# Kernel optimization log

Measured on AMD Instinct MI355X. Metric: run time of the kernel, lower is better.

Reference implementation:

```python
import jax, jax.numpy as jnp
from jax import lax
import numpy as np

D_MODEL = 1024
BATCH = 16
SEQ = 256
DEPTH = 4
DEC_BATCH = 2
DEC_SEQ = 2048
PAST_LEN = 256

GRID_W = 64
EPS = 1e-6
NEG_INF = -1e30
NA_HEADS = 8
NA_HEAD_DIM = 64
NA_WIDTH = NA_HEADS * NA_HEAD_DIM
NA_WIN_H = 8
NA_WIN_W = 16
NA_BAND_W = 2 * NA_WIN_W
LRU_WIDTH = 512
LRU_BLOCKS = 8
LRU_BLOCK = LRU_WIDTH // LRU_BLOCKS
LRU_CONV = 4
LRU_C = 8.0
CONV_WIDTH = 512
CONV_K = 3
SPLIT_SIZES = (NA_WIDTH,) * 4 + (LRU_WIDTH,) * 2 + (CONV_WIDTH,) * 4 + (D_MODEL,) * 3
IN_COLS = sum(SPLIT_SIZES)
SPLIT_IDX = tuple(np.cumsum(SPLIT_SIZES)[:-1].tolist())


def _rmsnorm(x, g):
    x32 = x.astype(jnp.float32)
    y = x32 * lax.rsqrt(jnp.mean(x32 * x32, axis=-1, keepdims=True) + EPS)
    return y.astype(x.dtype) * g


def _dwconv(x, w, left, right):
    K = w.shape[0]
    L = x.shape[1]
    xp = jnp.pad(x, ((0, 0), (left, right), (0, 0)))
    y = w[0] * xp[:, 0:L]
    for j in range(1, K):
        y = y + w[j] * xp[:, j:j + L]
    return y


def _lin_combine(e1, e2):
    a1, b1 = e1
    a2, b2 = e2
    return a1 * a2, a2 * b1 + b2


def _rglru(u, wa, ba, wx, bx, lam, h0, reverse):
    bsz, L, W = u.shape
    ub = u.reshape(bsz, L, LRU_BLOCKS, LRU_BLOCK)
    r = jax.nn.sigmoid(jnp.einsum('blnj,njk->blnk', ub, wa).reshape(bsz, L, W) + ba)
    i = jax.nn.sigmoid(jnp.einsum('blnj,njk->blnk', ub, wx).reshape(bsz, L, W) + bx)
    log_a = (-LRU_C * r.astype(jnp.float32)) * jax.nn.softplus(-lam.astype(jnp.float32))
    a = jnp.exp(log_a)
    b = jnp.sqrt(-jnp.expm1(2.0 * log_a)) * (i * u).astype(jnp.float32)
    a_cum, h = lax.associative_scan(_lin_combine, (a, b), axis=1, reverse=reverse)
    if h0 is not None:
        h = h + a_cum * h0.astype(jnp.float32)[:, None, :]
    h_last = h[:, 0] if reverse else h[:, -1]
    return h.astype(u.dtype), h_last.astype(u.dtype)


def _context_attention(q, k, v):
    s = jnp.einsum('bqhd,bkhd->bhqk', q, k).astype(jnp.float32) * (NA_HEAD_DIM ** -0.5)
    p = jax.nn.softmax(s, axis=-1).astype(v.dtype)
    o = jnp.einsum('bhqk,bkhd->bqhd', p, v)
    return o.reshape(q.shape[0], q.shape[1], NA_WIDTH)


def _neighbourhood_attention(q, k, v, ctx_k, ctx_v, rpb):
    bsz, L, H, Dh = q.shape
    rows = L // GRID_W
    kh = min(NA_WIN_H, rows)
    kw, kb = NA_WIN_W, NA_BAND_W
    ncb = GRID_W // kw
    r = np.arange(rows)
    row_idx = np.clip(r - kh // 2, 0, rows - kh)[:, None] + np.arange(kh)[None, :]
    win_start = np.clip(np.arange(GRID_W) - kw // 2, 0, GRID_W - kw)
    q_col = (np.arange(ncb) * kw)[:, None] + np.arange(kw)[None, :]
    band_idx = np.clip(np.arange(ncb) * kw - kw // 2, 0, GRID_W - kb)[:, None] + np.arange(kb)[None, :]
    qs = win_start[q_col][:, :, None]
    col_valid = (band_idx[:, None, :] >= qs) & (band_idx[:, None, :] < qs + kw)
    row_off = row_idx - r[:, None] + NA_WIN_H - 1
    col_off = np.clip(band_idx[:, None, :] - q_col[:, :, None], 1 - kw, kw - 1) + kw - 1
    bias = rpb[:, row_off[:, None, None, :, None], col_off[None, :, :, None, :]].astype(jnp.float32)
    bias = jnp.where(col_valid[None, None, :, :, None, :], bias, NEG_INF)
    bias = jnp.transpose(bias, (1, 2, 0, 3, 4, 5)).reshape(rows, ncb, H, kw, kh * kb)
    ri = row_idx[:, None, :, None]
    ci = band_idx[None, :, None, :]
    k_band = k.reshape(bsz, rows, GRID_W, H, Dh)[:, ri, ci]
    v_band = v.reshape(bsz, rows, GRID_W, H, Dh)[:, ri, ci]
    q_blk = q.reshape(bsz, rows, ncb, kw, H, Dh)
    scale = Dh ** -0.5
    s_loc = jnp.einsum('brnqhd,brnikhd->brnhqik', q_blk, k_band).reshape(bsz, rows, ncb, H, kw, kh * kb)
    s_ctx = jnp.einsum('brnqhd,bchd->brnhqc', q_blk, ctx_k)
    s = jnp.concatenate([s_loc.astype(jnp.float32) * scale + bias,
                         s_ctx.astype(jnp.float32) * scale], axis=-1)
    p = jax.nn.softmax(s, axis=-1).astype(v.dtype)
    p_loc = p[..., :kh * kb].reshape(bsz, rows, ncb, H, kw, kh, kb)
    p_ctx = p[..., kh * kb:]
    o = (jnp.einsum('brnhqik,brnikhd->brnqhd', p_loc, v_band)
         + jnp.einsum('brnhqc,bchd->brnqhd', p_ctx, ctx_v))
    return o.reshape(bsz, L, H * Dh)


def _layer(x, cond, norm_g, w_mod, b_mod, w_in, na_rpb, lru_conv_w, lru_conv_b,
           lru_wa, lru_ba, lru_wx, lru_bx, lru_lam, conv_w, w_br_na, w_br_lru,
           w_br_conv, w_out, ctx_k=None, ctx_v=None, ctx_h=None):
    bsz, L, _ = x.shape
    shift, scale, gate = jnp.split(jax.nn.silu(cond) @ w_mod + b_mod, 3, axis=-1)
    xm = _rmsnorm(x, norm_g) * (1.0 + scale[:, None]) + shift[:, None]
    (q, k, v, g_na, u, g_lru, c_b, c_c, c_h, g_conv,
     m_na, m_lru, m_conv) = jnp.split(xm @ w_in, SPLIT_IDX, axis=-1)
    heads = (bsz, L, NA_HEADS, NA_HEAD_DIM)
    q, k, v = q.reshape(heads), k.reshape(heads), v.reshape(heads)
    is_ctx = ctx_k is None
    if is_ctx:
        o_na = _context_attention(q, k, v)
        h0_f, h0_b = None, None
    else:
        o_na = _neighbourhood_attention(q, k, v, ctx_k, ctx_v, na_rpb)
        h0_f, h0_b = ctx_h[:, 0], ctx_h[:, 1]
    u_f = _dwconv(u, lru_conv_w[0], LRU_CONV - 1, 0) + lru_conv_b[0]
    u_b = _dwconv(u, lru_conv_w[1], 0, LRU_CONV - 1) + lru_conv_b[1]
    h_f, hT_f = _rglru(u_f, lru_wa[0], lru_ba[0], lru_wx[0], lru_bx[0], lru_lam[0], h0_f, False)
    h_b, hT_b = _rglru(u_b, lru_wa[1], lru_ba[1], lru_wx[1], lru_bx[1], lru_lam[1], h0_b, True)
    o_conv = c_b * _dwconv(c_c * c_h, conv_w, CONV_K // 2, CONV_K - 1 - CONV_K // 2)
    merged = (jax.nn.sigmoid(m_na) * ((o_na * jax.nn.silu(g_na)) @ w_br_na)
              + jax.nn.sigmoid(m_lru) * (((h_f + h_b) * jax.nn.silu(g_lru)) @ w_br_lru)
              + jax.nn.sigmoid(m_conv) * ((o_conv * jax.nn.silu(g_conv)) @ w_br_conv))
    x = x + gate[:, None] * (merged @ w_out)
    if is_ctx:
        return x, k, v, jnp.stack([hT_f, hT_b], axis=1)
    return x


def setup_inputs(seed: int = 0) -> dict:
    key = jax.random.key(seed)
    ks = jax.random.split(key, 26)

    def nrm(i, shape, s):
        return jax.random.normal(ks[i], shape, jnp.float32) * s

    d = D_MODEL
    u = jax.random.uniform(ks[25], (DEPTH, 2, LRU_WIDTH), jnp.float32, 0.9, 0.999)
    a0 = u ** (1.0 / LRU_C)
    return {
        'x_prompt': nrm(0, (BATCH, SEQ, d), 1.0),
        'x_sample': nrm(1, (DEC_BATCH, DEC_SEQ, d), 1.0),
        'cache_k': nrm(2, (DEC_BATCH, DEPTH, PAST_LEN, NA_HEADS, NA_HEAD_DIM), 1.0),
        'cache_v': nrm(3, (DEC_BATCH, DEPTH, PAST_LEN, NA_HEADS, NA_HEAD_DIM), 1.0),
        'state_lru': nrm(4, (DEC_BATCH, DEPTH, 2, LRU_WIDTH), 0.5),
        'c': nrm(5, (DEC_BATCH, d), 1.0),
        'c_ctx': nrm(6, (d,), 1.0),
        'norm_g': 1.0 + nrm(7, (DEPTH, d), 0.02),
        'w_mod': nrm(8, (DEPTH, d, 3 * d), 0.5 * d ** -0.5),
        'b_mod': nrm(9, (DEPTH, 3 * d), 0.01),
        'w_in': nrm(10, (DEPTH, d, IN_COLS), d ** -0.5),
        'na_rpb': nrm(11, (DEPTH, NA_HEADS, 2 * NA_WIN_H - 1, 2 * NA_WIN_W - 1), 0.1),
        'lru_conv_w': nrm(12, (DEPTH, 2, LRU_CONV, LRU_WIDTH), LRU_CONV ** -0.5),
        'lru_conv_b': nrm(13, (DEPTH, 2, LRU_WIDTH), 0.01),
        'lru_wa': nrm(14, (DEPTH, 2, LRU_BLOCKS, LRU_BLOCK, LRU_BLOCK), LRU_BLOCK ** -0.5),
        'lru_ba': nrm(15, (DEPTH, 2, LRU_WIDTH), 0.01),
        'lru_wx': nrm(16, (DEPTH, 2, LRU_BLOCKS, LRU_BLOCK, LRU_BLOCK), LRU_BLOCK ** -0.5),
        'lru_bx': nrm(17, (DEPTH, 2, LRU_WIDTH), 0.01),
        'lru_lam': jnp.log(a0) - jnp.log1p(-a0),
        'conv_w': nrm(18, (DEPTH, CONV_K, CONV_WIDTH), CONV_K ** -0.5),
        'w_br_na': nrm(19, (DEPTH, NA_WIDTH, d), NA_WIDTH ** -0.5),
        'w_br_lru': nrm(20, (DEPTH, LRU_WIDTH, d), LRU_WIDTH ** -0.5),
        'w_br_conv': nrm(21, (DEPTH, CONV_WIDTH, d), CONV_WIDTH ** -0.5),
        'w_out': nrm(22, (DEPTH, d, d), d ** -0.5),
        'final_g': 1.0 + nrm(23, (d,), 0.02),
    }


def reference(x_prompt, x_sample, cache_k, cache_v, state_lru, c, c_ctx, norm_g, w_mod, b_mod,
              w_in, na_rpb, lru_conv_w, lru_conv_b, lru_wa, lru_ba, lru_wx, lru_bx, lru_lam,
              conv_w, w_br_na, w_br_lru, w_br_conv, w_out, final_g):
    xp, xs = x_prompt, x_sample
    cond_ctx = c_ctx[None, :]
    new_k, new_v, new_h = [], [], []
    for l in range(DEPTH):
        lw = (norm_g[l], w_mod[l], b_mod[l], w_in[l], na_rpb[l], lru_conv_w[l], lru_conv_b[l],
              lru_wa[l], lru_ba[l], lru_wx[l], lru_bx[l], lru_lam[l], conv_w[l],
              w_br_na[l], w_br_lru[l], w_br_conv[l], w_out[l])
        xp, k_l, v_l, h_l = _layer(xp, cond_ctx, *lw)
        new_k.append(k_l)
        new_v.append(v_l)
        new_h.append(h_l)
        xs = _layer(xs, c, *lw, cache_k[:, l], cache_v[:, l], state_lru[:, l])
    y_prompt = _rmsnorm(xp, final_g)
    y_sample = _rmsnorm(xs, final_g)
    new_cache_k = jnp.stack(new_k, axis=1)
    new_cache_v = jnp.stack(new_v, axis=1)
    new_state_lru = jnp.stack(new_h, axis=1)
    return (y_prompt, y_sample, new_cache_k, new_cache_v, new_state_lru)
```

## Files before the change

kernel.hip:

```cpp
#include <hip/hip_runtime.h>
#include <hip/hip_cooperative_groups.h>
#include <cstdio>
#include <cstring>
namespace cg = cooperative_groups;

typedef unsigned short u16;
using bf16x8 = __attribute__((ext_vector_type(8))) short;
using f32x4 = __attribute__((ext_vector_type(4))) float;
using u32x4 = __attribute__((ext_vector_type(4))) unsigned;

#ifndef PROBE
#define PROBE 0
#endif
#define NTHREADS 512
#define SMEM_BYTES 131072
#define DYN_LDS (SMEM_BYTES + 64)

struct Params {
  const float *x_prompt, *x_sample, *cache_k, *cache_v, *state_lru, *c, *c_ctx, *norm_g, *w_mod, *b_mod,
      *w_in, *na_rpb, *lru_conv_w, *lru_conv_b, *lru_wa, *lru_ba, *lru_wx, *lru_bx, *lru_lam, *conv_w,
      *w_br_na, *w_br_lru, *w_br_conv, *w_out, *final_g;
  float* out;
  u16 *wt_in, *wt_br, *wt_out, *wgT, *ckb, *cvT, *xm, *P, *Vt, *Ana, *Alru, *Aconv, *merged, *hloc, *acum;
  float *mod, *xbuf, *Atot, *Htot, *sp8;
// ... 248 lines not shown
        for (int j = 0; j < NJ; ++j) {
          if (SWAP) acc[i][j] = __builtin_amdgcn_mfma_f32_16x16x32_bf16(bfr[ks][j], af[ks][i], acc[i][j], 0, 0, 0);
          else acc[i][j] = __builtin_amdgcn_mfma_f32_16x16x32_bf16(af[ks][i], bfr[ks][j], acc[i][j], 0, 0, 0);
        }
    __builtin_amdgcn_sched_group_barrier(0x100, 8, 0);
#pragma unroll
    for (int g = 0; g < 2 * (MI + NJ) - 8; ++g) {
      __builtin_amdgcn_sched_group_barrier(0x008, 2, 0);
      __builtin_amdgcn_sched_group_barrier(0x100, 1, 0);
    }
    __builtin_amdgcn_sched_group_barrier(0x008, 2 * MI * NJ - 2 * (2 * (MI + NJ) - 8), 0);
    __builtin_amdgcn_sched_barrier(0);
    asm volatile("s_waitcnt vmcnt(0)" ::: "memory");
    __builtin_amdgcn_s_barrier();
    asm volatile("" ::: "memory");
  }
#undef GLDS
}

template <int N> __device__ __forceinline__ void wait_vmcnt() {
  if (N == 0) asm volatile("s_waitcnt vmcnt(0)" ::: "memory");
  else if (N == 3) asm volatile("s_waitcnt vmcnt(3)" ::: "memory");
  else if (N == 4) asm volatile("s_waitcnt vmcnt(4)" ::: "memory");
  else if (N == 6) asm volatile("s_waitcnt vmcnt(6)" ::: "memory");
  else if (N == 8) asm volatile("s_waitcnt vmcnt(8)" ::: "memory");
  else asm volatile("s_waitcnt vmcnt(0)" ::: "memory");
}

template <int MI, int NJ, int WM, int WN, bool SWAP, bool PERM_A, bool PERM_B>
__device__ __forceinline__ void gemm_mainloop(const u16* __restrict__ A, int lda, const u16* __restrict__ B, int ldb,
                                              int K, f32x4 (&acc)[MI][NJ], char* smem) {
  constexpr int AR = WM * MI * 16, BR = WN * NJ * 16;
  constexpr int A_BYTES = AR * 64, STAGE = (AR + BR) * 64;
  constexpr int LA = AR / 128, LB = BR / 128, NL = LA + LB;
  const int tid = otid512(), lane = tid & 63, wave = tid >> 6;
  const int wm = wave / WN, wn = wave % WN, fr = lane & 15, fq = lane >> 4;
  const int lr = tid >> 2, lc = (tid & 3) ^ ((4 - ((lr >> 2) & 3)) & 3);
  const u16* ag = A + (size_t)(PERM_A ? perm64(lr) : lr) * lda + lc * 8;
  const u16* bg = B + (size_t)(PERM_B ? perm64(lr) : lr) * ldb + lc * 8;
  char* sA = smem + tid * 16;
  char* sB = smem + A_BYTES + tid * 16;
#define GLDS(gp, lp) __builtin_amdgcn_global_load_lds((const unsigned*)(gp), (unsigned*)(lp), 16, 0, 0)
#define ISSUE_TILE(kt_, st_)                                                                         \
  {                                                                                                  \
    _Pragma("unroll") for (int i = 0; i < LA; ++i)                                                   \
        GLDS(ag + (size_t)i * 128 * lda + (kt_) * 32, sA + (st_) * STAGE + i * 8192);                \
    _Pragma("unroll") for (int i = 0; i < LB; ++i)                                                   \
        GLDS(bg + (size_t)i * 128 * ldb + (kt_) * 32, sB + (st_) * STAGE + i * 8192);                \
  }
  const int nk = K >> 5;
  ISSUE_TILE(0, 0);
  ISSUE_TILE(1, 1);
  ISSUE_TILE(2, 2);
  const int rch = (fq ^ ((4 - ((fr >> 2) & 3)) & 3)) << 4;
  const int aoff = (wm * MI * 16 + fr) * 64 + rch, boff = A_BYTES + (wn * NJ * 16 + fr) * 64 + rch;
  for (int kt = 0; kt < nk; ++kt) {
    if (kt + 2 < nk) wait_vmcnt<2 * NL>();
    else if (kt + 1 < nk) wait_vmcnt<NL>();
    else wait_vmcnt<0>();
    __builtin_amdgcn_s_barrier();
    asm volatile("" ::: "memory");
    if (kt + 3 < nk) ISSUE_TILE(kt + 3, (kt + 3) & 3);
    const char* cA = smem + (kt & 3) * STAGE + aoff;
    const char* cB = smem + (kt & 3) * STAGE + boff;
    bf16x8 af[MI], bfr[NJ];
#pragma unroll
    for (int j = 0; j < NJ; ++j) bfr[j] = *(const bf16x8*)(cB + j * 1024);
#pragma unroll
    for (int i = 0; i < MI; ++i) af[i] = *(const bf16x8*)(cA + i * 1024);
#pragma unroll
    for (int i = 0; i < MI; ++i)
#pragma unroll
      for (int j = 0; j < NJ; ++j) {
        if (SWAP) acc[i][j] = __builtin_amdgcn_mfma_f32_16x16x32_bf16(bfr[j], af[i], acc[i][j], 0, 0, 0);
        else acc[i][j] = __builtin_amdgcn_mfma_f32_16x16x32_bf16(af[i], bfr[j], acc[i][j], 0, 0, 0);
      }
  }
  __syncthreads();
#undef ISSUE_TILE
#undef GLDS
}

template <int MI, int NJ>
__device__ __forceinline__ void zero_acc(f32x4 (&acc)[MI][NJ]) {
#pragma unroll
  for (int i = 0; i < MI; ++i)
#pragma unroll
    for (int j = 0; j < NJ; ++j) acc[i][j] = f32x4{0.f, 0.f, 0.f, 0.f};
}

__device__ void phaseA(const Params& p, int l, char* smem) {
  const int tid = otid512(), lane = tid & 63, wave = tid >> 6;
  const int wm = wave >> 2, wn = wave & 3, fr = lane & 15, fq = lane >> 4;
  const u16* W = p.wt_in + (size_t)l * 8192 * 1024;
  float* newk = p.out + 8388608;
  float* newv = p.out + 16777216;
  for (int id = blockIdx.x; id < 1024; id += gridDim.x) {
    const int xcd = id & 7, j_ = id >> 3;
    const int mt = xcd * 4 + (j_ & 3), nt = (j_ >> 5) * 8 + ((j_ >> 2) & 7);
    const int m0 = mt * 256, n0 = nt * 256;
    f32x4 acc[8][4];
    zero_acc<8, 4>(acc);
    const u16* A = p.xm + (size_t)m0 * 1024;
    const u16* B = W + (size_t)n0 * 1024;
    if (n0 >= 1024 && n0 < 1536) {
      gemm_mainloop64<8, 4, 2, 4, false, true, false>(A, 1024, B, 1024, 1024, acc, smem);
#pragma unroll
      for (int g = 0; g < 2; ++g)
#pragma unroll
        for (int j = 0; j < 4; ++j) {
          const int tok0 = m0 + wm * 128 + g * 64 + fq * 16;
          const int vc = n0 + wn * 64 + j * 16 + fr - 1024;
          uint4 w0 = make_uint4(pack2(acc[g * 4 + 0][j][0], acc[g * 4 + 0][j][1]), pack2(acc[g * 4 + 0][j][2], acc[g * 4 + 0][j][3]),
                                pack2(acc[g * 4 + 1][j][0], acc[g * 4 + 1][j][1]), pack2(acc[g * 4 + 1][j][2], acc[g * 4 + 1][j][3]));
          uint4 w1 = make_uint4(pack2(acc[g * 4 + 2][j][0], acc[g * 4 + 2][j][1]), pack2(acc[g * 4 + 2][j][2], acc[g * 4 + 2][j][3]),
                                pack2(acc[g * 4 + 3][j][0], acc[g * 4 + 3][j][1]), pack2(acc[g * 4 + 3][j][2], acc[g * 4 + 3][j][3]));
          *(uint4*)(p.Vt + (size_t)vc * 8192 + tok0) = w0;
          *(uint4*)(p.Vt + (size_t)vc * 8192 + tok0 + 8) = w1;
          if (tok0 < 4096) {
#pragma unroll
            for (int i4 = 0; i4 < 4; ++i4)
#pragma unroll
              for (int jj = 0; jj < 4; ++jj) {
                const int t = tok0 + i4 * 4 + jj;
                newv[((size_t)((t >> 8) * 4 + l) * 256 + (t & 255)) * 512 + vc] = acc[g * 4 + i4][j][jj];
              }
          }
        }
    } else {
      gemm_mainloop64<8, 4, 2, 4, true, false, true>(A, 1024, B, 1024, 1024, acc, smem);
      const bool isK = (n0 >= 512 && n0 < 1024);
#pragma unroll
      for (int i = 0; i < 8; ++i) {
        const int t = m0 + wm * 128 + i * 16 + fr;
        const int col = n0 + wn * 64 + fq * 16;
        uint4 w0 = make_uint4(pack2(acc[i][0][0], acc[i][0][1]), pack2(acc[i][0][2], acc[i][0][3]),
                              pack2(acc[i][1][0], acc[i][1][1]), pack2(acc[i][1][2], acc[i][1][3]));
        uint4 w1 = make_uint4(pack2(acc[i][2][0], acc[i][2][1]), pack2(acc[i][2][2], acc[i][2][3]),
                              pack2(acc[i][3][0], acc[i][3][1]), pack2(acc[i][3][2], acc[i][3][3]));
        *(uint4*)(p.P + (size_t)t * 8192 + col) = w0;
        *(uint4*)(p.P + (size_t)t * 8192 + col + 8) = w1;
        if (isK && t < 4096) {
          float* dst = newk + ((size_t)((t >> 8) * 4 + l) * 256 + (t & 255)) * 512 + (col - 512);
#pragma unroll
          for (int j = 0; j < 4; ++j) *(float4*)(dst + j * 4) = make_float4(acc[i][j][0], acc[i][j][1], acc[i][j][2], acc[i][j][3]);
        }
      }
    }
  }
}

__device__ __forceinline__ bf16x8 ld16(const u16* ptr) { return *(const bf16x8*)ptr; }

__device__ void attn_unit(const Params& p, int l, int unit, char* smem) {
  const int lane = otid() & 63, fr = lane & 15, fq = lane >> 4;
  const bool lat = unit >= 2048;
  int b, h, qtok0, r = 0, n = 0, row0 = 0, band0 = 0;
  if (!lat) {
    b = unit >> 7; h = (unit >> 4) & 7;
    qtok0 = b * 256 + (unit & 15) * 16;
  } else {
    int u = unit - 2048;
    b = u >> 10; r = (u >> 5) & 31; n = (u >> 3) & 3; h = u & 7;
    qtok0 = 4096 + b * 2048 + r * 64 + n * 16;
    row0 = min(max(r - 4, 0), 24);
    band0 = min(max(16 * n - 8, 0), 32);
  }
  const u16* qp = p.P + (size_t)(qtok0 + fr) * 8192 + h * 64 + fq * 8;
  const bf16x8 q0 = ld16(qp), q1 = ld16(qp + 32);
  f32x4 o[4];
#pragma unroll
  for (int dt = 0; dt < 4; ++dt) o[dt] = f32x4{0.f, 0.f, 0.f, 0.f};
  float m = -1e30f, lsum = 0.f;
  float* rpb = (float*)(smem + 57344 + __builtin_amdgcn_readfirstlane(otid() >> 6) * 2048);
  if (lat) {
    const float* rg = p.na_rpb + (size_t)(l * 8 + h) * 15 * 31;
#pragma unroll
    for (int i = 0; i < 8; ++i) {
      const int idx = lane + 64 * i;
      if (idx < 465) rpb[idx] = rg[idx];
    }
    asm volatile("s_waitcnt vmcnt(0) lgkmcnt(0)" ::: "memory");
  }
  const int qc = 16 * n + fr;
  const int wst = min(max(qc - 8, 0), 48);
  const int nchunks = lat ? 8 : 4;
  const u16 *kb, *vb;
  int kstride, kslab, vstride, vslab;
#define CHUNK_PTRS(c)                                                                                          \
  if (!lat) {                                                                                                  \
    const size_t key0 = (size_t)b * 256 + (c) * 64;                                                            \
    kb = p.P + key0 * 8192 + 512 + h * 64; kstride = 8192; kslab = 32 * 8192;                                  \
    vb = p.Vt + (size_t)(h * 64) * 8192 + key0; vstride = 8192; vslab = 32;                                    \
  } else if ((c) < 4) {                                                                                        \
    const size_t tok = 4096 + (size_t)b * 2048 + (row0 + (c) * 2) * 64 + band0;                                \
    kb = p.P + tok * 8192 + 512 + h * 64; kstride = 8192; kslab = 64 * 8192;                                   \
    vb = p.Vt + (size_t)(h * 64) * 8192 + tok; vstride = 8192; vslab = 64;                                     \
  } else {                                                                                                     \
    kb = p.ckb + ((size_t)(b * 4 + l) * 256 + ((c) - 4) * 64) * 512 + h * 64; kstride = 512; kslab = 32 * 512; \
    vb = p.cvT + (size_t)((b * 4 + l) * 8 + h) * 64 * 256 + ((c) - 4) * 64; vstride = 256; vslab = 32;         \
  }
  bf16x8 kf[8];
  CHUNK_PTRS(0);
#pragma unroll
  for (int mt = 0; mt < 4; ++mt) {
    const u16* kp = kb + (size_t)(mt >> 1) * kslab + (size_t)((fr >> 2) * 8 + (mt & 1) * 4 + (fr & 3)) * kstride + fq * 8;
    kf[2 * mt] = ld16(kp); kf[2 * mt + 1] = ld16(kp + 32);
  }
#pragma unroll 1
  for (int c = 0; c < nchunks; ++c) {
    const bool local = lat && c < 4;
    bf16x8 vf[8];
#pragma unroll
    for (int sl = 0; sl < 2; ++sl)
#pragma unroll
      for (int dt = 0; dt < 4; ++dt) vf[sl * 4 + dt] = ld16(vb + sl * vslab + (size_t)(dt * 16 + fr) * vstride + fq * 8);
    float bs[16];
    if (local) {
#pragma unroll
      for (int mt = 0; mt < 4; ++mt) {
        const int row_off = row0 + c * 2 + (mt >> 1) - r + 7;
#pragma unroll
        for (int jj = 0; jj < 4; ++jj) {
          const int kc = band0 + fq * 8 + (mt & 1) * 4 + jj;
          const int col_off = min(max(kc - qc, -15), 15) + 15;
          bs[mt * 4 + jj] = rpb[row_off * 31 + col_off];
        }
      }
    } else {
#pragma unroll
      for (int e = 0; e < 16; ++e) bs[e] = 0.f;
    }
    __builtin_amdgcn_sched_barrier(0);
    f32x4 s[4];
#pragma unroll
    for (int mt = 0; mt < 4; ++mt) {
      f32x4 z = f32x4{0.f, 0.f, 0.f, 0.f};
      z = __builtin_amdgcn_mfma_f32_16x16x32_bf16(kf[2 * mt], q0, z, 0, 0, 0);
      s[mt] = __builtin_amdgcn_mfma_f32_16x16x32_bf16(kf[2 * mt + 1], q1, z, 0, 0, 0);
    }
    __builtin_amdgcn_sched_barrier(0);
    if (c + 1 < nchunks) {
      CHUNK_PTRS(c + 1);
#pragma unroll
      for (int mt = 0; mt < 4; ++mt) {
        const u16* kp = kb + (size_t)(mt >> 1) * kslab + (size_t)((fr >> 2) * 8 + (mt & 1) * 4 + (fr & 3)) * kstride + fq * 8;
        kf[2 * mt] = ld16(kp); kf[2 * mt + 1] = ld16(kp + 32);
      }
    }
    __builtin_amdgcn_sched_barrier(0);
    float cmax = -1e30f;
#pragma unroll
    for (int mt = 0; mt < 4; ++mt)
#pragma unroll
      for (int jj = 0; jj < 4; ++jj) {
        float v = s[mt][jj] * 0.125f + bs[mt * 4 + jj];
        const int kc = band0 + fq * 8 + (mt & 1) * 4 + jj;
        const bool valid = !local || ((kc >= wst) && (kc < wst + 16));
        v = valid ? v : -1e30f;
        s[mt][jj] = v;
        cmax = fmaxf(cmax, v);
      }
    cmax = fmaxf(cmax, __shfl_xor(cmax, 16));
    cmax = fmaxf(cmax, __shfl_xor(cmax, 32));
    const float mnew = fmaxf(m, cmax);
    const float alpha = __expf(m - mnew);
    m = mnew;
    lsum *= alpha;
#pragma unroll
    for (int dt = 0; dt < 4; ++dt) o[dt] *= alpha;
#pragma unroll
    for (int mt = 0; mt < 4; ++mt)
#pragma unroll
      for (int jj = 0; jj < 4; ++jj) {
        float pv = __expf(s[mt][jj] - m);
        lsum += pv;
        s[mt][jj] = pv;
      }
#pragma unroll
    for (int sl = 0; sl < 2; ++sl) {
      u32x4 pw = {pack2(s[2 * sl][0], s[2 * sl][1]), pack2(s[2 * sl][2], s[2 * sl][3]),
                  pack2(s[2 * sl + 1][0], s[2 * sl + 1][1]), pack2(s[2 * sl + 1][2], s[2 * sl + 1][3])};
      bf16x8 pb = __builtin_bit_cast(bf16x8, pw);
#pragma unroll
      for (int dt = 0; dt < 4; ++dt) {
        o[dt] = __builtin_amdgcn_mfma_f32_16x16x32_bf16(vf[sl * 4 + dt], pb, o[dt], 0, 0, 0);
      }
    }
  }
#undef CHUNK_PTRS
  lsum += __shfl_xor(lsum, 16);
  lsum += __shfl_xor(lsum, 32);
  const float inv = 1.f / lsum;
  const size_t t = qtok0 + fr;
#pragma unroll
  for (int dt = 0; dt < 4; ++dt) {
    int d0 = h * 64 + dt * 16 + fq * 4;
    uint2 g = *(const uint2*)(p.P + t * 8192 + 1536 + d0);
    float y0 = o[dt][0] * inv * silu(lo16(g.x)), y1 = o[dt][1] * inv * silu(hi16(g.x));
    float y2 = o[dt][2] * inv * silu(lo16(g.y)), y3 = o[dt][3] * inv * silu(hi16(g.y));
    *(uint2*)(p.Ana + t * 512 + d0) = make_uint2(pack2(y0, y1), pack2(y2, y3));
  }
}

__device__ void lru_unit(const Params& p, int l, int unit, char* smem) {
  const int tid = otid(), lane = tid & 63, wave = tid >> 6, fr = lane & 15, fq = lane >> 4;
  const int blk = unit & 7, dir = (unit >> 3) & 1, cs = unit >> 4;
  const int t0 = cs * 64;
  int seq_lo, seq_hi;
  if (cs < 64) { seq_lo = (cs >> 2) * 256; seq_hi = seq_lo + 256; }
  else { seq_lo = 4096 + ((cs - 64) >> 5) * 2048; seq_hi = seq_lo + 2048; }
  u16* uraw = (u16*)smem;
  u16* udb = (u16*)(smem + 8704);
  float* sa = (float*)(smem + 8704 + 9216);
  float* sb = sa + 4096;
  float* stot = sb + 4096;
  const int wbase = dir ? t0 : t0 - 3;
#pragma unroll
  for (int i = 0; i < 3; ++i) {
    int row = (tid >> 3) + i * 32, ch8 = tid & 7;
    if (row < 67) {
      int t = wbase + row;
      uint4 v = make_uint4(0, 0, 0, 0);
      if (t >= seq_lo && t < seq_hi) v = *(const uint4*)(p.P + (size_t)t * 8192 + 2048 + blk * 64 + ch8 * 8);
      *(uint4*)(uraw + row * 64 + ch8 * 8) = v;
    }
  }
  __syncthreads();
  {
    const int ch = tid & 63, tg = tid >> 6;
    const int cw = blk * 64 + ch;
    const float* cwp = p.lru_conv_w + (size_t)((l * 2 + dir) * 4) * 512 + cw;
    const float w0 = cwp[0], w1 = cwp[512], w2 = cwp[1024], w3 = cwp[1536];
    const float cb = p.lru_conv_b[(l * 2 + dir) * 512 + cw];
    float uw[19];
#pragma unroll
    for (int q = 0; q < 19; ++q) uw[q] = bf2f(uraw[(tg * 16 + q) * 64 + ch]);
#pragma unroll
    for (int q = 0; q < 16; ++q) {
      const int t = tg * 16 + q;
      float ud = cb + w0 * uw[q] + w1 * uw[q + 1] + w2 * uw[q + 2] + w3 * uw[q + 3];
      sb[t * 64 + ch] = ud;
      udb[t * 72 + ch] = (u16)f2bf(ud);
    }
  }
  __syncthreads();
  {
    f32x4 ar[4], ai[4];
#pragma unroll
    for (int nt = 0; nt < 4; ++nt) { ar[nt] = f32x4{0.f, 0.f, 0.f, 0.f}; ai[nt] = f32x4{0.f, 0.f, 0.f, 0.f}; }
    const u16* wr = p.wgT + (size_t)(((l * 2 + dir) * 2 + 0) * 8 + blk) * 4096;
    const u16* wi = p.wgT + (size_t)(((l * 2 + dir) * 2 + 1) * 8 + blk) * 4096;
#pragma unroll
    for (int ks = 0; ks < 2; ++ks) {
      bf16x8 af = *(const bf16x8*)(udb + (wave * 16 + fr) * 72 + ks * 32 + fq * 8);
#pragma unroll
      for (int nt = 0; nt < 4; ++nt) {
        bf16x8 br = ld16(wr + (nt * 16 + fr) * 64 + ks * 32 + fq * 8);
        bf16x8 bi = ld16(wi + (nt * 16 + fr) * 64 + ks * 32 + fq * 8);
        ar[nt] = __builtin_amdgcn_mfma_f32_16x16x32_bf16(af, br, ar[nt], 0, 0, 0);
        ai[nt] = __builtin_amdgcn_mfma_f32_16x16x32_bf16(af, bi, ai[nt], 0, 0, 0);
      }
    }
#pragma unroll
    for (int nt = 0; nt < 4; ++nt) {
      const int k = nt * 16 + fr, cw = blk * 64 + k;
      const int pi = (l * 2 + dir) * 512 + cw;
      const float ba = p.lru_ba[pi], bx = p.lru_bx[pi];
      const float sp = p.sp8[pi];
#pragma unroll
      for (int jj = 0; jj < 4; ++jj) {
        const int t = wave * 16 + fq * 4 + jj;
        float rg = sigm(ar[nt][jj] + ba), ig = sigm(ai[nt][jj] + bx);
        float la = -rg * sp;
        float a = __expf(la);
        float ud = sb[t * 64 + k];
        float x2 = 2.f * la;
        float ser = -x2 * (1.f + x2 * (0.5f + x2 * (0.16666667f + x2 * (0.041666668f + x2 * (0.0083333338f + x2 * 0.0013888889f)))));
        float om = x2 > -0.5f ? ser : 1.f - a * a;
        float bb = __builtin_amdgcn_sqrtf(om) * (ig * ud);
        sa[t * 64 + k] = a;
        sb[t * 64 + k] = bb;
      }
    }
  }
  __syncthreads();
  {
    const int ch = tid & 63, sub = tid >> 6;
    float h = 0.f, ac = 1.f;
    float av[16], hv[16];
#pragma unroll
    for (int q = 0; q < 16; ++q) {
      const int pos = sub * 16 + q;
      const int t = dir ? 63 - pos : pos;
      av[q] = sa[t * 64 + ch]; hv[q] = sb[t * 64 + ch];
    }
#pragma unroll
    for (int q = 0; q < 16; ++q) {
      h = av[q] * h + hv[q];
      ac *= av[q];
      av[q] = ac; hv[q] = h;
    }
    stot[(sub * 64 + ch) * 2] = ac;
    stot[(sub * 64 + ch) * 2 + 1] = h;
    __syncthreads();
    float cA = 1.f, cH = 0.f;
    for (int s2 = 0; s2 < sub; ++s2) {
      float A2 = stot[(s2 * 64 + ch) * 2], H2 = stot[(s2 * 64 + ch) * 2 + 1];
      cH = A2 * cH + H2;
      cA *= A2;
    }
    u16* hl = p.hloc + ((size_t)dir * 8192 + t0) * 512 + blk * 64 + ch;
    u16* acp = p.acum + ((size_t)dir * 8192 + t0) * 512 + blk * 64 + ch;
    float hf = 0.f, af = 1.f;
#pragma unroll
    for (int q = 0; q < 16; ++q) {
      const int pos = sub * 16 + q;
      const int t = dir ? 63 - pos : pos;
      hf = hv[q] + av[q] * cH;
      af = av[q] * cA;
      hl[(size_t)t * 512] = (u16)f2bf(hf);
      acp[(size_t)t * 512] = (u16)f2bf(af);
    }
    if (sub == 3) {
      p.Atot[(size_t)(cs * 2 + dir) * 512 + blk * 64 + ch] = af;
      p.Htot[(size_t)(cs * 2 + dir) * 512 + blk * 64 + ch] = hf;
    }
  }
  __syncthreads();
}

__device__ void phaseB(const Params& p, int l, char* smem, int mode = 0) {
  const int wave = __builtin_amdgcn_readfirstlane(otid() >> 6);
  for (int it = vbid(); it < 3072; it += NVB) {
    if (it < 1024) { if (mode != 2) attn_unit(p, l, it * 4 + wave, smem); }
    else if (mode != 1) lru_unit(p, l, it - 1024, smem);
  }
}

__device__ __forceinline__ void unpack8(uint4 v, float (&f)[8]) {
  f[0] = lo16(v.x); f[1] = hi16(v.x); f[2] = lo16(v.y); f[3] = hi16(v.y);
  f[4] = lo16(v.z); f[5] = hi16(v.z); f[6] = lo16(v.w); f[7] = hi16(v.w);
}
__device__ void phaseB2(const Params& p, int l, char* smem) {
  const int tid = otid();
  float* scar = (float*)smem;
  float* new_state = p.out + 25165824;
  for (int u = vbid(); u < 512; u += NVB) {
    const int cs = u >> 2, quarter = u & 3;
    int first, c, nch, b, seq_lo, seq_hi;
    const bool lat = cs >= 64;
    if (!lat) { b = cs >> 2; c = cs & 3; nch = 4; first = b * 4; seq_lo = b * 256; seq_hi = seq_lo + 256; }
    else { b = (cs - 64) >> 5; c = (cs - 64) & 31; nch = 32; first = 64 + b * 32; seq_lo = 4096 + b * 2048; seq_hi = seq_lo + 2048; }
    {
      const int dir = tid >> 7, ch = quarter * 128 + (tid & 127);
      float carry = lat ? p.state_lru[(size_t)((b * 4 + l) * 2 + dir) * 512 + ch] : 0.f;
      const int nprev = dir ? (nch - 1 - c) : c;
      const int start = dir ? (nch - 1) : 0, step = dir ? -1 : 1;
      if (!lat) {
        float A_[3], H_[3];
#pragma unroll
        for (int s = 0; s < 3; ++s) {
          const int cc = min(max(start + step * s, 0), 3);
          const size_t ix = (size_t)((first + cc) * 2 + dir) * 512 + ch;
          A_[s] = p.Atot[ix]; H_[s] = p.Htot[ix];
        }
#pragma unroll
        for (int s = 0; s < 3; ++s) if (s < nprev) carry = A_[s] * carry + H_[s];
        const bool last = dir ? (c == 0) : (c == 3);
        if (last) {
          const size_t ix = (size_t)(cs * 2 + dir) * 512 + ch;
          new_state[(size_t)((b * 4 + l) * 2 + dir) * 512 + ch] = p.Atot[ix] * carry + p.Htot[ix];
        }
      } else {
        float A_[31], H_[31];
#pragma unroll
        for (int s = 0; s < 31; ++s) {
          const int cc = min(max(start + step * s, 0), 31);
          const size_t ix = (size_t)((first + cc) * 2 + dir) * 512 + ch;
          A_[s] = p.Atot[ix]; H_[s] = p.Htot[ix];
        }
#pragma unroll
        for (int s = 0; s < 31; ++s) if (s < nprev) carry = A_[s] * carry + H_[s];
      }
      scar[tid] = carry;
    }
    __syncthreads();
    {
      const int c8 = tid & 15, ch0 = quarter * 128 + c8 * 8;
      float cf[8], cb[8], w0[8], w1[8], w2[8];
#pragma unroll
      for (int e = 0; e < 8; ++e) {
        cf[e] = scar[c8 * 8 + e]; cb[e] = scar[128 + c8 * 8 + e];
        w0[e] = p.conv_w[(l * 3 + 0) * 512 + ch0 + e]; w1[e] = p.conv_w[(l * 3 + 1) * 512 + ch0 + e];
        w2[e] = p.conv_w[(l * 3 + 2) * 512 + ch0 + e];
      }
#pragma unroll 2
      for (int i = 0; i < 4; ++i) {
        const int t = cs * 64 + (tid >> 4) + i * 16;
        const u16* pr = p.P + (size_t)t * 8192 + ch0;
        const uint4 z4 = make_uint4(0u, 0u, 0u, 0u);
        uint4 hf4 = *(const uint4*)(p.hloc + (size_t)t * 512 + ch0), af4 = *(const uint4*)(p.acum + (size_t)t * 512 + ch0);
        uint4 hb4 = *(const uint4*)(p.hloc + ((size_t)8192 + t) * 512 + ch0), ab4 = *(const uint4*)(p.acum + ((size_t)8192 + t) * 512 + ch0);
        uint4 gl4 = *(const uint4*)(pr + 2560), cb4 = *(const uint4*)(pr + 3072), gc4 = *(const uint4*)(pr + 4608);
        uint4 cc1 = *(const uint4*)(pr + 3584), chh1 = *(const uint4*)(pr + 4096);
        uint4 cc0 = z4, chh0 = z4, cc2 = z4, chh2 = z4;
        if (t - 1 >= seq_lo) { cc0 = *(const uint4*)(pr - 8192 + 3584); chh0 = *(const uint4*)(pr - 8192 + 4096); }
        if (t + 1 < seq_hi) { cc2 = *(const uint4*)(pr + 8192 + 3584); chh2 = *(const uint4*)(pr + 8192 + 4096); }
        float hf[8], af[8], hb[8], ab[8], gl[8], cbv[8], gc[8], a0[8], b0[8], a1[8], b1[8], a2[8], b2[8], ol[8], oc[8];
        unpack8(hf4, hf); unpack8(af4, af); unpack8(hb4, hb); unpack8(ab4, ab); unpack8(gl4, gl); unpack8(cb4, cbv); unpack8(gc4, gc);
        unpack8(cc0, a0); unpack8(chh0, b0); unpack8(cc1, a1); unpack8(chh1, b1); unpack8(cc2, a2); unpack8(chh2, b2);
#pragma unroll
        for (int e = 0; e < 8; ++e) {
          float h = (hf[e] + af[e] * cf[e]) + (hb[e] + ab[e] * cb[e]);
          ol[e] = h * silu(gl[e]);
          float conv = w0[e] * (a0[e] * b0[e]) + w1[e] * (a1[e] * b1[e]) + w2[e] * (a2[e] * b2[e]);
          oc[e] = cbv[e] * conv * silu(gc[e]);
        }
        *(uint4*)(p.Alru + (size_t)t * 512 + ch0) = make_uint4(pack2(ol[0], ol[1]), pack2(ol[2], ol[3]), pack2(ol[4], ol[5]), pack2(ol[6], ol[7]));
        *(uint4*)(p.Aconv + (size_t)t * 512 + ch0) = make_uint4(pack2(oc[0], oc[1]), pack2(oc[2], oc[3]), pack2(oc[4], oc[5]), pack2(oc[6], oc[7]));
      }
    }
    __syncthreads();
  }
}

__device__ void phaseC1(const Params& p, int l, char* smem) {
  const int tid = otid512(), lane = tid & 63, wave = tid >> 6;
  const int wm = wave >> 1, wn = wave & 1, fr = lane & 15, fq = lane >> 4;
  for (int id = blockIdx.x; id < 256; id += gridDim.x) {
    const int xcd = id & 7, j_ = id >> 3;
    const int mt = xcd * 4 + (j_ >> 3), nt = j_ & 7;
    const int m0 = mt * 256, n0 = nt * 128;
    f32x4 tot[4][4];
    zero_acc<4, 4>(tot);
#pragma unroll 1
    for (int br = 0; br < 3; ++br) {
      f32x4 acc[4][4];
      zero_acc<4, 4>(acc);
      const u16* A = p.Ana + (size_t)br * 8192 * 512 + (size_t)m0 * 512;
      const u16* B = p.wt_br + (size_t)(l * 3 + br) * 1024 * 512 + (size_t)n0 * 512;
      gemm_mainloop<4, 4, 4, 2, true, false, true>(A, 512, B, 512, 512, acc, smem);
#pragma unroll
      for (int i = 0; i < 4; ++i) {
        const int t = m0 + wm * 64 + i * 16 + fr;
        const int col = n0 + wn * 64 + fq * 16;
        const u16* gp = p.P + (size_t)t * 8192 + 5120 + br * 1024 + col;
        uint4 g0 = *(const uint4*)gp, g1 = *(const uint4*)(gp + 8);
        tot[i][0][0] += sigm(lo16(g0.x)) * acc[i][0][0]; tot[i][0][1] += sigm(hi16(g0.x)) * acc[i][0][1];
        tot[i][0][2] += sigm(lo16(g0.y)) * acc[i][0][2]; tot[i][0][3] += sigm(hi16(g0.y)) * acc[i][0][3];
        tot[i][1][0] += sigm(lo16(g0.z)) * acc[i][1][0]; tot[i][1][1] += sigm(hi16(g0.z)) * acc[i][1][1];
        tot[i][1][2] += sigm(lo16(g0.w)) * acc[i][1][2]; tot[i][1][3] += sigm(hi16(g0.w)) * acc[i][1][3];
        tot[i][2][0] += sigm(lo16(g1.x)) * acc[i][2][0]; tot[i][2][1] += sigm(hi16(g1.x)) * acc[i][2][1];
        tot[i][2][2] += sigm(lo16(g1.y)) * acc[i][2][2]; tot[i][2][3] += sigm(hi16(g1.y)) * acc[i][2][3];
        tot[i][3][0] += sigm(lo16(g1.z)) * acc[i][3][0]; tot[i][3][1] += sigm(hi16(g1.z)) * acc[i][3][1];
        tot[i][3][2] += sigm(lo16(g1.w)) * acc[i][3][2]; tot[i][3][3] += sigm(hi16(g1.w)) * acc[i][3][3];
      }
    }
#pragma unroll
    for (int i = 0; i < 4; ++i) {
      const int t = m0 + wm * 64 + i * 16 + fr;
      const int col = n0 + wn * 64 + fq * 16;
      uint4 w0 = make_uint4(pack2(tot[i][0][0], tot[i][0][1]), pack2(tot[i][0][2], tot[i][0][3]),
                            pack2(tot[i][1][0], tot[i][1][1]), pack2(tot[i][1][2], tot[i][1][3]));
      uint4 w1 = make_uint4(pack2(tot[i][2][0], tot[i][2][1]), pack2(tot[i][2][2], tot[i][2][3]),
                            pack2(tot[i][3][0], tot[i][3][1]), pack2(tot[i][3][2], tot[i][3][3]));
      *(uint4*)(p.merged + (size_t)t * 1024 + col) = w0;
      *(uint4*)(p.merged + (size_t)t * 1024 + col + 8) = w1;
    }
  }
}

__device__ void phaseC2(const Params& p, int l, char* smem) {
  const int tid = otid512(), lane = tid & 63, wave = tid >> 6;
  const int wm = wave >> 1, wn = wave & 1, fr = lane & 15, fq = lane >> 4;
  for (int id = blockIdx.x; id < 256; id += gridDim.x) {
    const int xcd = id & 7, j_ = id >> 3;
    const int mt = xcd * 4 + (j_ >> 3), nt = j_ & 7;
    const int m0 = mt * 256, n0 = nt * 128;
    f32x4 acc[4][4];
    zero_acc<4, 4>(acc);
    gemm_mainloop<4, 4, 4, 2, true, false, true>(p.merged + (size_t)m0 * 1024, 1024,
                                                 p.wt_out + (size_t)l * 1024 * 1024 + (size_t)n0 * 1024, 1024, 1024, acc, smem);
    if (PROBE == 10) {
      gemm_mainloop<4, 4, 4, 2, true, false, true>(p.merged + (size_t)m0 * 1024, 1024,
                                                   p.wt_out + (size_t)l * 1024 * 1024 + (size_t)n0 * 1024, 1024, 1024, acc, smem);
#pragma unroll
      for (int i = 0; i < 4; ++i)
// ... 169 lines not shown
```

Before: 1.665 ms.

## Stage shared attention K/V tiles in LDS via async global-to-LDS double buffering

The attention work item now groups four waves so that they share the same key/value tiles. Each chunk of K and V is loaded once into swizzled LDS through global_load_lds, double-buffered, and synchronised with block barriers, replacing per-wave register loads from global memory. Latent items are regrouped so the four waves cover the four column bands of one row and head, and they load full 64-wide rows (12 chunks of 32-key slices instead of 8 chunks). The aim is to cut redundant global traffic. In exchange it adds a barrier every chunk and does some extra loading of rows outside each band's window.

```diff
diff --git a/kernel.hip b/kernel.hip
--- a/kernel.hip
+++ b/kernel.hip
@@ -424,143 +424,135 @@
 
 __device__ __forceinline__ bf16x8 ld16(const u16* ptr) { return *(const bf16x8*)ptr; }
 
-__device__ void attn_unit(const Params& p, int l, int unit, char* smem) {
-  const int lane = otid() & 63, fr = lane & 15, fq = lane >> 4;
-  const bool lat = unit >= 2048;
+__device__ void attn_item(const Params& p, int l, int item, char* smem) {
+  const int tid = otid(), lane = tid & 63, fr = lane & 15, fq = lane >> 4;
+  const int wave = __builtin_amdgcn_readfirstlane(tid >> 6);
+  const bool lat = item >= 512;
   int b, h, qtok0, r = 0, n = 0, row0 = 0, band0 = 0;
   if (!lat) {
+    const int unit = item * 4 + wave;
     b = unit >> 7; h = (unit >> 4) & 7;
     qtok0 = b * 256 + (unit & 15) * 16;
   } else {
-    int u = unit - 2048;
-    b = u >> 10; r = (u >> 5) & 31; n = (u >> 3) & 3; h = u & 7;
+    const int u = (item - 512) * 4 + wave;
+    b = u >> 10; r = (u >> 5) & 31; h = (u >> 2) & 7; n = u & 3;
     qtok0 = 4096 + b * 2048 + r * 64 + n * 16;
     row0 = min(max(r - 4, 0), 24);
     band0 = min(max(16 * n - 8, 0), 32);
   }
+  float* rpb = (float*)(smem + 57344 + wave * 2048);
+  if (lat) {
+    const float* rg = p.na_rpb + (size_t)(l * 8 + h) * 15 * 31;
+#pragma unroll
+    for (int i = 0; i < 8; ++i) {
+      const int idx = lane + 64 * i;
+      if (idx < 465) rpb[idx] = rg[idx];
+    }
+  }
   const u16* qp = p.P + (size_t)(qtok0 + fr) * 8192 + h * 64 + fq * 8;
   const bf16x8 q0 = ld16(qp), q1 = ld16(qp + 32);
   f32x4 o[4];
 #pragma unroll
   for (int dt = 0; dt < 4; ++dt) o[dt] = f32x4{0.f, 0.f, 0.f, 0.f};
   float m = -1e30f, lsum = 0.f;
-  float* rpb = (float*)(smem + 57344 + __builtin_amdgcn_readfirstlane(otid() >> 6) * 2048);
-  if (lat) {
-    const float* rg = p.na_rpb + (size_t)(l * 8 + h) * 15 * 31;
-#pragma unroll
-    for (int i = 0; i < 8; ++i) {
-      const int idx = lane + 64 * i;
-      if (idx < 465) rpb[idx] = rg[idx];
-    }
-    asm volatile("s_waitcnt vmcnt(0) lgkmcnt(0)" ::: "memory");
-  }
   const int qc = 16 * n + fr;
   const int wst = min(max(qc - 8, 0), 48);
-  const int nchunks = lat ? 8 : 4;
-  const u16 *kb, *vb;
-  int kstride, kslab, vstride, vslab;
-#define CHUNK_PTRS(c)                                                                                          \
-  if (!lat) {                                                                                                  \
-    const size_t key0 = (size_t)b * 256 + (c) * 64;                                                            \
-    kb = p.P + key0 * 8192 + 512 + h * 64; kstride = 8192; kslab = 32 * 8192;                                  \
-    vb = p.Vt + (size_t)(h * 64) * 8192 + key0; vstride = 8192; vslab = 32;                                    \
-  } else if ((c) < 4) {                                                                                        \
-    const size_t tok = 4096 + (size_t)b * 2048 + (row0 + (c) * 2) * 64 + band0;                                \
-    kb = p.P + tok * 8192 + 512 + h * 64; kstride = 8192; kslab = 64 * 8192;                                   \
-    vb = p.Vt + (size_t)(h * 64) * 8192 + tok; vstride = 8192; vslab = 64;                                     \
-  } else {                                                                                                     \
-    kb = p.ckb + ((size_t)(b * 4 + l) * 256 + ((c) - 4) * 64) * 512 + h * 64; kstride = 512; kslab = 32 * 512; \
-    vb = p.cvT + (size_t)((b * 4 + l) * 8 + h) * 64 * 256 + ((c) - 4) * 64; vstride = 256; vslab = 32;         \
-  }
-  bf16x8 kf[8];
-  CHUNK_PTRS(0);
-#pragma unroll
-  for (int mt = 0; mt < 4; ++mt) {
-    const u16* kp = kb + (size_t)(mt >> 1) * kslab + (size_t)((fr >> 2) * 8 + (mt & 1) * 4 + (fr & 3)) * kstride + fq * 8;
-    kf[2 * mt] = ld16(kp); kf[2 * mt + 1] = ld16(kp + 32);
-  }
+  const int nch = lat ? 12 : 4;
+  const int lrow = tid >> 3, lpc = tid & 7;
+  const int klc = lpc ^ (((lrow >> 1) & 1) | (((lrow >> 3) & 3) << 1));
+  const int vlc = lpc ^ ((lrow >> 1) & 7);
+#define GLDS(gp, lp) __builtin_amdgcn_global_load_lds((const unsigned*)(gp), (unsigned*)(lp), 16, 0, 0)
+#define ISSUE_CHUNK(c)                                                                                           \
+  {                                                                                                              \
+    const u16 *kb_, *vb_; size_t ks_, vs_;                                                                       \
+    if (!lat) {                                                                                                  \
+      const size_t key0 = (size_t)b * 256 + (c) * 64;                                                            \
+      kb_ = p.P + key0 * 8192 + 512 + h * 64; ks_ = 8192;                                                        \
+      vb_ = p.Vt + (size_t)(h * 64) * 8192 + key0; vs_ = 8192;                                                   \
+    } else if ((c) < 8) {                                                                                        \
+      const size_t tok = 4096 + (size_t)b * 2048 + (row0 + (c)) * 64;                                            \
+      kb_ = p.P + tok * 8192 + 512 + h * 64; ks_ = 8192;                                                         \
+      vb_ = p.Vt + (size_t)(h * 64) * 8192 + tok; vs_ = 8192;                                                    \
+    } else {                                                                                                     \
+      kb_ = p.ckb + ((size_t)(b * 4 + l) * 256 + ((c) - 8) * 64) * 512 + h * 64; ks_ = 512;                      \
+      vb_ = p.cvT + (size_t)((b * 4 + l) * 8 + h) * 64 * 256 + ((c) - 8) * 64; vs_ = 256;                        \
+    }                                                                                                            \
+    char* dst_ = smem + ((c) & 1) * 16384 + tid * 16;                                                            \
+    GLDS(kb_ + (size_t)lrow * ks_ + klc * 8, dst_);                                                              \
+    GLDS(kb_ + (size_t)(lrow + 32) * ks_ + klc * 8, dst_ + 4096);                                                \
+    GLDS(vb_ + (size_t)lrow * vs_ + vlc * 8, dst_ + 8192);                                                       \
+    GLDS(vb_ + (size_t)(lrow + 32) * vs_ + vlc * 8, dst_ + 12288);                                               \
+  }
+  ISSUE_CHUNK(0);
 #pragma unroll 1
-  for (int c = 0; c < nchunks; ++c) {
-    const bool local = lat && c < 4;
-    bf16x8 vf[8];
-#pragma unroll
-    for (int sl = 0; sl < 2; ++sl)
-#pragma unroll
-      for (int dt = 0; dt < 4; ++dt) vf[sl * 4 + dt] = ld16(vb + sl * vslab + (size_t)(dt * 16 + fr) * vstride + fq * 8);
-    float bs[16];
-    if (local) {
-#pragma unroll
-      for (int mt = 0; mt < 4; ++mt) {
-        const int row_off = row0 + c * 2 + (mt >> 1) - r + 7;
+  for (int c = 0; c < nch; ++c) {
+    asm volatile("s_waitcnt vmcnt(0) lgkmcnt(0)" ::: "memory");
+    __syncthreads();
+    if (c + 1 < nch) ISSUE_CHUNK(c + 1);
+    const char* kbuf = smem + (c & 1) * 16384;
+    const char* vbuf = kbuf + 8192;
+    const bool local = lat && c < 8;
+    const int nsl = local ? 1 : 2;
+    const int row_off = row0 + c - r + 7;
+#pragma unroll 1
+    for (int sl = 0; sl < nsl; ++sl) {
+      const int koff = local ? band0 : sl * 32;
+      f32x4 s[2];
+#pragma unroll
+      for (int e = 0; e < 2; ++e) {
+        const int krow = koff + (fr >> 2) * 8 + e * 4 + (fr & 3);
+        const int fk = ((krow >> 1) & 1) | (((krow >> 3) & 3) << 1);
+        const bf16x8 a0 = *(const bf16x8*)(kbuf + krow * 128 + ((fq ^ fk) << 4));
+        const bf16x8 a1 = *(const bf16x8*)(kbuf + krow * 128 + (((4 + fq) ^ fk) << 4));
+        f32x4 z = f32x4{0.f, 0.f, 0.f, 0.f};
+        z = __builtin_amdgcn_mfma_f32_16x16x32_bf16(a0, q0, z, 0, 0, 0);
+        s[e] = __builtin_amdgcn_mfma_f32_16x16x32_bf16(a1, q1, z, 0, 0, 0);
+      }
+      bf16x8 vf[4];
+#pragma unroll
+      for (int dt = 0; dt < 4; ++dt) {
+        const int drow = dt * 16 + fr;
+        vf[dt] = *(const bf16x8*)(vbuf + drow * 128 + ((((koff >> 3) + fq) ^ ((drow >> 1) & 7)) << 4));
+      }
+      float cmax = -1e30f;
+#pragma unroll
+      for (int e = 0; e < 2; ++e)
 #pragma unroll
         for (int jj = 0; jj < 4; ++jj) {
-          const int kc = band0 + fq * 8 + (mt & 1) * 4 + jj;
-          const int col_off = min(max(kc - qc, -15), 15) + 15;
-          bs[mt * 4 + jj] = rpb[row_off * 31 + col_off];
+          float v = s[e][jj] * 0.125f;
+          if (local) {
+            const int kc = band0 + fq * 8 + e * 4 + jj;
+            const int col_off = min(max(kc - qc, -15), 15) + 15;
+            const bool valid = (kc >= wst) && (kc < wst + 16);
+            v = valid ? v + rpb[row_off * 31 + col_off] : -1e30f;
+          }
+          s[e][jj] = v;
+          cmax = fmaxf(cmax, v);
         }
-      }
-    } else {
-#pragma unroll
-      for (int e = 0; e < 16; ++e) bs[e] = 0.f;
-    }
-    __builtin_amdgcn_sched_barrier(0);
-    f32x4 s[4];
-#pragma unroll
-    for (int mt = 0; mt < 4; ++mt) {
-      f32x4 z = f32x4{0.f, 0.f, 0.f, 0.f};
-      z = __builtin_amdgcn_mfma_f32_16x16x32_bf16(kf[2 * mt], q0, z, 0, 0, 0);
-      s[mt] = __builtin_amdgcn_mfma_f32_16x16x32_bf16(kf[2 * mt + 1], q1, z, 0, 0, 0);
-    }
-    __builtin_amdgcn_sched_barrier(0);
-    if (c + 1 < nchunks) {
-      CHUNK_PTRS(c + 1);
-#pragma unroll
-      for (int mt = 0; mt < 4; ++mt) {
-        const u16* kp = kb + (size_t)(mt >> 1) * kslab + (size_t)((fr >> 2) * 8 + (mt & 1) * 4 + (fr & 3)) * kstride + fq * 8;
-        kf[2 * mt] = ld16(kp); kf[2 * mt + 1] = ld16(kp + 32);
-      }
-    }
-    __builtin_amdgcn_sched_barrier(0);
-    float cmax = -1e30f;
-#pragma unroll
-    for (int mt = 0; mt < 4; ++mt)
-#pragma unroll
-      for (int jj = 0; jj < 4; ++jj) {
-        float v = s[mt][jj] * 0.125f + bs[mt * 4 + jj];
-        const int kc = band0 + fq * 8 + (mt & 1) * 4 + jj;
-        const bool valid = !local || ((kc >= wst) && (kc < wst + 16));
-        v = valid ? v : -1e30f;
-        s[mt][jj] = v;
-        cmax = fmaxf(cmax, v);
-      }
-    cmax = fmaxf(cmax, __shfl_xor(cmax, 16));
-    cmax = fmaxf(cmax, __shfl_xor(cmax, 32));
-    const float mnew = fmaxf(m, cmax);
-    const float alpha = __expf(m - mnew);
-    m = mnew;
-    lsum *= alpha;
-#pragma unroll
-    for (int dt = 0; dt < 4; ++dt) o[dt] *= alpha;
-#pragma unroll
-    for (int mt = 0; mt < 4; ++mt)
-#pragma unroll
-      for (int jj = 0; jj < 4; ++jj) {
-        float pv = __expf(s[mt][jj] - m);
-        lsum += pv;
-        s[mt][jj] = pv;
-      }
-#pragma unroll
-    for (int sl = 0; sl < 2; ++sl) {
-      u32x4 pw = {pack2(s[2 * sl][0], s[2 * sl][1]), pack2(s[2 * sl][2], s[2 * sl][3]),
-                  pack2(s[2 * sl + 1][0], s[2 * sl + 1][1]), pack2(s[2 * sl + 1][2], s[2 * sl + 1][3])};
-      bf16x8 pb = __builtin_bit_cast(bf16x8, pw);
-#pragma unroll
-      for (int dt = 0; dt < 4; ++dt) {
-        o[dt] = __builtin_amdgcn_mfma_f32_16x16x32_bf16(vf[sl * 4 + dt], pb, o[dt], 0, 0, 0);
-      }
-    }
-  }
-#undef CHUNK_PTRS
+      cmax = fmaxf(cmax, __shfl_xor(cmax, 16));
+      cmax = fmaxf(cmax, __shfl_xor(cmax, 32));
+      const float mnew = fmaxf(m, cmax);
+      const float alpha = __expf(m - mnew);
+      m = mnew;
+      lsum *= alpha;
+#pragma unroll
+      for (int dt = 0; dt < 4; ++dt) o[dt] *= alpha;
+#pragma unroll
+      for (int e = 0; e < 2; ++e)
+#pragma unroll
+        for (int jj = 0; jj < 4; ++jj) {
+          const float pv = __expf(s[e][jj] - m);
+          lsum += pv;
+          s[e][jj] = pv;
+        }
+      u32x4 pw = {pack2(s[0][0], s[0][1]), pack2(s[0][2], s[0][3]), pack2(s[1][0], s[1][1]), pack2(s[1][2], s[1][3])};
+      const bf16x8 pb = __builtin_bit_cast(bf16x8, pw);
+#pragma unroll
+      for (int dt = 0; dt < 4; ++dt) o[dt] = __builtin_amdgcn_mfma_f32_16x16x32_bf16(vf[dt], pb, o[dt], 0, 0, 0);
+    }
+  }
+#undef ISSUE_CHUNK
+#undef GLDS
   lsum += __shfl_xor(lsum, 16);
   lsum += __shfl_xor(lsum, 32);
   const float inv = 1.f / lsum;
@@ -573,6 +565,7 @@
     float y2 = o[dt][2] * inv * silu(lo16(g.y)), y3 = o[dt][3] * inv * silu(hi16(g.y));
     *(uint2*)(p.Ana + t * 512 + d0) = make_uint2(pack2(y0, y1), pack2(y2, y3));
   }
+  __syncthreads();
 }
 
 __device__ void lru_unit(const Params& p, int l, int unit, char* smem) {
@@ -705,7 +698,7 @@
 __device__ void phaseB(const Params& p, int l, char* smem, int mode = 0) {
   const int wave = __builtin_amdgcn_readfirstlane(otid() >> 6);
   for (int it = vbid(); it < 3072; it += NVB) {
-    if (it < 1024) { if (mode != 2) attn_unit(p, l, it * 4 + wave, smem); }
+    if (it < 1024) { if (mode != 2) attn_item(p, l, it, smem); }
     else if (mode != 1) lru_unit(p, l, it - 1024, smem);
   }
 }
```

After: 1.598 ms. 4.0% less time.
